# Kernel tuning notes

Measured on AMD Instinct MI355X. Metric: run time of the kernel, lower is better.

The kernel has to match this reference:

```python
"""Hybrid bidirectional encoder block: parallel head groups (Hymba-style) of an FNet Fourier mixer and a bidirectional RWKV-7 time mixer, then a SwiGLU FFN, each sub-layer with DeepNorm post-LayerNorm.

Inputs: x (BATCH, SEQ, D_MODEL) float32 plus per-layer parameters stacked on a leading DEPTH axis.
Output: (BATCH, SEQ, D_MODEL).
"""
import jax, jax.numpy as jnp
from jax import lax

D_MODEL = 2048
BATCH = 8
SEQ = 2048
DEPTH = 1

MIX_WIDTH = D_MODEL
FOURIER_WIDTH = D_MODEL // 4
FOURIER_GROUPS = 4
FOURIER_GROUP_DIM = FOURIER_WIDTH // FOURIER_GROUPS
RWKV_WIDTH = MIX_WIDTH - FOURIER_WIDTH
RWKV_HEAD_DIM = 64
RWKV_HEADS = RWKV_WIDTH // RWKV_HEAD_DIM
DECAY_LORA = 64
ICLR_LORA = 64
GATE_LORA = 224
D_FF = -(-8 * D_MODEL // (3 * 256)) * 256
ALPHA = (2.0 * DEPTH) ** 0.25
BETA = (8.0 * DEPTH) ** -0.25
LN_EPS = 1e-5
GN_EPS = 64e-5

F_OFF = 0
R_OFF = F_OFF + FOURIER_WIDTH
K_OFF = R_OFF + RWKV_WIDTH
V_OFF = K_OFF + RWKV_WIDTH
G_OFF = V_OFF + RWKV_WIDTH
WF_OFF = G_OFF + GATE_LORA
WB_OFF = WF_OFF + DECAY_LORA
AF_OFF = WB_OFF + DECAY_LORA
AB_OFF = AF_OFF + ICLR_LORA
IN_COLS = AB_OFF + ICLR_LORA
SHIFT_COLS = IN_COLS - R_OFF


def _layernorm(x, g, b):
    xf = x.astype(jnp.float32)
    mu = jnp.mean(xf, -1, keepdims=True)
    var = jnp.mean(jnp.square(xf - mu), -1, keepdims=True)
    return ((xf - mu) * lax.rsqrt(var + LN_EPS)).astype(x.dtype) * g + b


def _centred_shift(p):
    z = jnp.zeros_like(p[:, :1])
    prev = jnp.concatenate([z, p[:, :-1]], axis=1)
    nxt = jnp.concatenate([p[:, 1:], z], axis=1)
    return 0.5 * (prev + nxt)


def _fourier_mixer(u):
    B, S, _ = u.shape
    ug = u.reshape(B, S, FOURIER_GROUPS, FOURIER_GROUP_DIM).astype(jnp.float32)
    f = jnp.fft.fft2(ug, axes=(1, 3), norm="ortho").real
    return f.reshape(B, S, FOURIER_WIDTH).astype(u.dtype)


def _wkv_scan(r, w, k, v, a, b):
    Bn, H2, N = r.shape[1:]

    def step(state, inp):
        r_t, w_t, k_t, v_t, a_t, b_t = inp
        sa = jnp.einsum('bhij,bhj->bhi', state, a_t)
        state = (state * w_t[:, :, None, :] + sa[..., None] * b_t[:, :, None, :]
                 + v_t[..., None] * k_t[:, :, None, :])
        y_t = jnp.einsum('bhij,bhj->bhi', state, r_t)
        return state, y_t

    s0 = jnp.zeros((Bn, H2, N, N), jnp.float32)
    _, y = lax.scan(step, s0, (r, w, k, v, a, b))
    return y


def _rwkv7_bidir(p, mu_shift, w_up_f, w_up_b, w0_f, w0_b, a_up_f, a_up_b, a0_f, a0_b,
                 g_up, k_k, k_a, r_k, lnx_g, lnx_b):
    B, S, _ = p.shape
    H, N = RWKV_HEADS, RWKV_HEAD_DIM
    p = p + (_centred_shift(p) - p) * mu_shift
    o = lambda off, n: p[..., off - R_OFF: off - R_OFF + n]
    r, k, v = o(R_OFF, RWKV_WIDTH), o(K_OFF, RWKV_WIDTH), o(V_OFF, RWKV_WIDTH)
    g = jax.nn.sigmoid(o(G_OFF, GATE_LORA)) @ g_up

    def decay(wd, up, w0):
        wl = -jax.nn.softplus(-(w0 + jnp.tanh(wd) @ up)) - 0.5
        return jnp.exp(-jnp.exp(wl.astype(jnp.float32)))

    w_f = decay(o(WF_OFF, DECAY_LORA), w_up_f, w0_f)
    w_b = decay(o(WB_OFF, DECAY_LORA), w_up_b, w0_b)
    a_f = jax.nn.sigmoid(a0_f + o(AF_OFF, ICLR_LORA) @ a_up_f)
    a_b = jax.nn.sigmoid(a0_b + o(AB_OFF, ICLR_LORA) @ a_up_b)

    heads = lambda t: t.reshape(B, S, H, N)
    kk = heads(k * k_k).astype(jnp.float32)
    kk = kk / jnp.maximum(jnp.linalg.norm(kk, axis=-1, keepdims=True), 1e-12)
    k_f = k * (1.0 + (a_f - 1.0) * k_a)
    k_b = k * (1.0 + (a_b - 1.0) * k_a)

    flip = lambda t: jnp.flip(t, axis=1)
    f32 = lambda t: heads(t).astype(jnp.float32)

    def both(tf, tb):
        return jnp.swapaxes(jnp.concatenate([tf, flip(tb)], axis=2), 0, 1)

    y = _wkv_scan(both(f32(r), f32(r)), both(f32(w_f), f32(w_b)), both(f32(k_f), f32(k_b)),
                  both(f32(v), f32(v)), both(-kk, -kk),
                  both(kk * f32(a_f), kk * f32(a_b)))
    y = jnp.swapaxes(y, 0, 1)
    y = y[:, :, :H] + flip(y[:, :, H:])
    mu = jnp.mean(y, -1, keepdims=True)
    var = jnp.mean(jnp.square(y - mu), -1, keepdims=True)
    y = ((y - mu) * lax.rsqrt(var + GN_EPS)).reshape(B, S, RWKV_WIDTH).astype(p.dtype)
    y = y * lnx_g + lnx_b
    bonus = jnp.sum(heads(r) * heads(k_f + k_b) * r_k, -1, keepdims=True) * heads(v)
    return (y + bonus.reshape(B, S, RWKV_WIDTH)) * g


def setup_inputs(seed: int = 0) -> dict:
    key = jax.random.key(seed)
    ks = iter(jax.random.split(key, 32))
    L, D, RW = DEPTH, D_MODEL, RWKV_WIDTH
    nrm = lambda shape, scale: jax.random.normal(next(ks), shape, jnp.float32) * scale
    uni = lambda shape, lo, hi: jax.random.uniform(next(ks), shape, jnp.float32, lo, hi)
    x = nrm((BATCH, SEQ, D), 1.0)
    w_in = nrm((L, D, IN_COLS), D ** -0.5)
    w_in = w_in.at[:, :, V_OFF:V_OFF + RW].multiply(BETA)
    return {
        "x": x,
        "w_in": w_in,
        "mu_shift": uni((L, SHIFT_COLS), 0.0, 1.0),
        "w_up_f": nrm((L, DECAY_LORA, RW), 0.1 * DECAY_LORA ** -0.5),
        "w_up_b": nrm((L, DECAY_LORA, RW), 0.1 * DECAY_LORA ** -0.5),
        "w0_f": uni((L, RW), -5.0, 0.0),
        "w0_b": uni((L, RW), -5.0, 0.0),
        "a_up_f": nrm((L, ICLR_LORA, RW), ICLR_LORA ** -0.5),
        "a_up_b": nrm((L, ICLR_LORA, RW), ICLR_LORA ** -0.5),
        "a0_f": nrm((L, RW), 0.1),
        "a0_b": nrm((L, RW), 0.1),
        "g_up": nrm((L, GATE_LORA, RW), GATE_LORA ** -0.5),
        "k_k": 0.85 + nrm((L, RW), 0.02),
        "k_a": 1.0 + nrm((L, RW), 0.02),
        "r_k": nrm((L, RWKV_HEADS, RWKV_HEAD_DIM), 0.1),
        "lnx_g": 1.0 + nrm((L, RW), 0.02),
        "lnx_b": nrm((L, RW), 0.02),
        "w_out": nrm((L, MIX_WIDTH, D), BETA * MIX_WIDTH ** -0.5),
        "ln1_g": 1.0 + nrm((L, D), 0.02),
        "ln1_b": nrm((L, D), 0.02),
        "w_ffn_gate": nrm((L, D, D_FF), BETA * D ** -0.5),
        "w_ffn_up": nrm((L, D, D_FF), BETA * D ** -0.5),
        "w_ffn_down": nrm((L, D_FF, D), BETA * D_FF ** -0.5),
        "ln2_g": 1.0 + nrm((L, D), 0.02),
        "ln2_b": nrm((L, D), 0.02),
    }


def reference(x, w_in, mu_shift, w_up_f, w_up_b, w0_f, w0_b, a_up_f, a_up_b, a0_f, a0_b,
              g_up, k_k, k_a, r_k, lnx_g, lnx_b, w_out, ln1_g, ln1_b,
              w_ffn_gate, w_ffn_up, w_ffn_down, ln2_g, ln2_b):
    for l in range(DEPTH):
        proj = jnp.einsum('bsd,dc->bsc', x, w_in[l])
        y_fourier = _fourier_mixer(proj[..., F_OFF:R_OFF])
        y_rwkv = _rwkv7_bidir(proj[..., R_OFF:], mu_shift[l], w_up_f[l], w_up_b[l],
                              w0_f[l], w0_b[l], a_up_f[l], a_up_b[l], a0_f[l], a0_b[l],
                              g_up[l], k_k[l], k_a[l], r_k[l], lnx_g[l], lnx_b[l])
        mix = jnp.einsum('bsc,cd->bsd', jnp.concatenate([y_fourier, y_rwkv], -1), w_out[l])
        h = _layernorm(ALPHA * x + mix, ln1_g[l], ln1_b[l])
        ff = jax.nn.silu(h @ w_ffn_gate[l]) * (h @ w_ffn_up[l])
        x = _layernorm(ALPHA * h + ff @ w_ffn_down[l], ln2_g[l], ln2_b[l])
    return x
```

## Files before the change

### kernel.hip

```cpp
#include <hip/hip_runtime.h>
#include <hip/hip_cooperative_groups.h>
#include <cstdio>
#include <cstdint>
namespace cg = cooperative_groups;

#ifndef N_LAUNCH_MODE
#define N_LAUNCH_MODE 1
#endif

#define LAS __attribute__((address_space(3)))
typedef unsigned short bf16_t;
typedef short bf16x8 __attribute__((ext_vector_type(8)));
typedef float f32x4 __attribute__((ext_vector_type(4)));
typedef float f32x2 __attribute__((ext_vector_type(2)));
typedef unsigned u32x4 __attribute__((ext_vector_type(4)));
typedef unsigned u32x2 __attribute__((ext_vector_type(2)));

constexpr int NTOK = 16384, DM = 2048, SEQ = 2048, NB = 8;
constexpr int INP = 5632;
constexpr int RW = 1536, NH = 24;
constexpr int R_OFF = 512, K_OFF = 2048, V_OFF = 3584, G_OFF = 5120;
constexpr int DFF = 5632;
constexpr float ALPHA = 1.189207115002721f;
constexpr float LN_EPS = 1e-5f, GN_EPS = 64e-5f;
// ... 86 lines not shown
};

struct EpiBf16 {
    static constexpr bool PERM = true;
    bf16_t* O; int ldc;
    __device__ __forceinline__ void operator()(const f32x4 (&acc)[2][2][4][2], const Unit& u, int wr, int wc, int fr, int fq) const {
        const int row0 = u.pm * BM + wr * 64 + fr, col0 = u.pn * BM + wc * 32 + 8 * fq;
#pragma unroll
        for (int ai = 0; ai < 2; ++ai)
#pragma unroll
            for (int m = 0; m < 4; ++m) { bf16_t* rowp = O + (size_t)(row0 + ai * HALF + m * 16) * ldc + col0;
#pragma unroll
                for (int bj = 0; bj < 2; ++bj) { const f32x4 v0 = acc[ai][bj][m][0], v1 = acc[ai][bj][m][1];
                    u32x4 w; w.x = cvt_pk_bf16(v0[0], v0[1]); w.y = cvt_pk_bf16(v0[2], v0[3]); w.z = cvt_pk_bf16(v1[0], v1[1]); w.w = cvt_pk_bf16(v1[2], v1[3]);
                    *(u32x4*)(rowp + bj * HALF) = w; } }
    }
};
struct EpiLora {
    static constexpr bool PERM = true;
    bf16_t* O; const float* bias; int qoff;
    __device__ __forceinline__ void operator()(const f32x4 (&acc)[2][2][4][2], const Unit& u, int wr, int wc, int fr, int fq) const {
        const int q = u.pn / 6 + qoff, cb = (u.pn % 6) * BM + wc * 32 + 8 * fq;
        const int row0 = u.pm * BM + wr * 64 + fr;
        bf16_t* base = O + (size_t)q * OUT5_STRIDE + cb;
        const float* bp = bias + (q & 3) * RW + cb;
        const float sc = (q < 2) ? -0.6065306597126334f : 1.0f;
#pragma unroll
        for (int ai = 0; ai < 2; ++ai)
#pragma unroll
            for (int m = 0; m < 4; ++m) { bf16_t* rowp = base + (size_t)(row0 + ai * HALF + m * 16) * RW;
#pragma unroll
                for (int bj = 0; bj < 2; ++bj) { f32x4 v0 = acc[ai][bj][m][0], v1 = acc[ai][bj][m][1];
                    if (q < 4) { const f32x4 c0 = *(const f32x4*)(bp + bj * HALF), c1 = *(const f32x4*)(bp + bj * HALF + 4);
#pragma unroll
                        for (int j = 0; j < 4; ++j) { v0[j] = sc * sigmoidf_(v0[j] + c0[j]); v1[j] = sc * sigmoidf_(v1[j] + c1[j]); } }
                    u32x4 w; w.x = cvt_pk_bf16(v0[0], v0[1]); w.y = cvt_pk_bf16(v0[2], v0[3]); w.z = cvt_pk_bf16(v1[0], v1[1]); w.w = cvt_pk_bf16(v1[2], v1[3]);
                    *(u32x4*)(rowp + bj * HALF) = w; }
                asm volatile("" ::: "memory"); }
    }
};
struct EpiCdft {
    static constexpr bool PERM = true;
    bf16_t* O;
    __device__ __forceinline__ void operator()(const f32x4 (&acc)[2][2][4][2], const Unit& u, int wr, int wc, int fr, int fq) const {
        const int row0 = u.pm * BM + wr * 64 + fr, tok0 = u.pn * BM + wc * 32 + 8 * fq;
        const int b = tok0 >> 11, pos0 = tok0 & 2047;
#pragma unroll
        for (int ai = 0; ai < 2; ++ai)
#pragma unroll
            for (int m = 0; m < 4; ++m) { const int mm = row0 + ai * HALF + m * 16, part = mm >> 9, np = mm & 511;
                bf16_t* rowp = O + ((size_t)(b * 512 + np) * 4096 + part * 2048 + pos0);
#pragma unroll
                for (int bj = 0; bj < 2; ++bj) { const f32x4 v0 = acc[ai][bj][m][0], v1 = acc[ai][bj][m][1];
                    u32x4 w; w.x = cvt_pk_bf16(v0[0], v0[1]); w.y = cvt_pk_bf16(v0[2], v0[3]); w.z = cvt_pk_bf16(v1[0], v1[1]); w.w = cvt_pk_bf16(v1[2], v1[3]);
                    *(u32x4*)(rowp + bj * HALF) = w; } }
    }
};
struct EpiResF32 {
    static constexpr bool PERM = false;
    float* C; const float* res;
    __device__ __forceinline__ void operator()(const f32x4 (&acc)[2][2][4][2], const Unit& u, int wr, int wc, int fr, int fq) const {
        const int row0 = u.pm * BM + wr * 64 + fr, col0 = u.pn * BM + wc * 32 + 4 * fq;
#pragma unroll
        for (int ai = 0; ai < 2; ++ai)
#pragma unroll
            for (int m = 0; m < 4; ++m) { const size_t off = (size_t)(row0 + ai * HALF + m * 16) * DM + col0;
#pragma unroll
                for (int bj = 0; bj < 2; ++bj)
#pragma unroll
                    for (int n = 0; n < 2; ++n) { const f32x4 rs = *(const f32x4*)(res + off + bj * HALF + n * 16); *(f32x4*)(C + off + bj * HALF + n * 16) = acc[ai][bj][m][n] + ALPHA * rs; }
                asm volatile("" ::: "memory"); }
    }
};
struct EpiResToBf16 {
    static constexpr bool PERM = true;
    bf16_t* O; const float* res;
    __device__ __forceinline__ void operator()(const f32x4 (&acc)[2][2][4][2], const Unit& u, int wr, int wc, int fr, int fq) const {
        const int row0 = u.pm * BM + wr * 64 + fr, col0 = u.pn * BM + wc * 32 + 8 * fq;
#pragma unroll
        for (int ai = 0; ai < 2; ++ai)
#pragma unroll
            for (int m = 0; m < 4; ++m) { const size_t off = (size_t)(row0 + ai * HALF + m * 16) * DM + col0;
#pragma unroll
                for (int bj = 0; bj < 2; ++bj) { const f32x4 r0 = *(const f32x4*)(res + off + bj * HALF), r1 = *(const f32x4*)(res + off + bj * HALF + 4);
                    const f32x4 v0 = acc[ai][bj][m][0] + ALPHA * r0, v1 = acc[ai][bj][m][1] + ALPHA * r1;
                    u32x4 w; w.x = cvt_pk_bf16(v0[0], v0[1]); w.y = cvt_pk_bf16(v0[2], v0[3]); w.z = cvt_pk_bf16(v1[0], v1[1]); w.w = cvt_pk_bf16(v1[2], v1[3]);
                    *(u32x4*)(O + off + bj * HALF) = w; }
                asm volatile("" ::: "memory"); }
    }
};
struct EpiResBfToBf {
    static constexpr bool PERM = true;
    bf16_t* O; const bf16_t* res;
    __device__ __forceinline__ void operator()(const f32x4 (&acc)[2][2][4][2], const Unit& u, int wr, int wc, int fr, int fq) const {
        const int row0 = u.pm * BM + wr * 64 + fr, col0 = u.pn * BM + wc * 32 + 8 * fq;
#pragma unroll
        for (int ai = 0; ai < 2; ++ai)
#pragma unroll
            for (int m = 0; m < 4; ++m) { const size_t off = (size_t)(row0 + ai * HALF + m * 16) * DM + col0;
#pragma unroll
                for (int bj = 0; bj < 2; ++bj) { const u32x4 rb = *(const u32x4*)(res + off + bj * HALF);
                    const f32x4 r0 = {__uint_as_float(rb.x << 16), __uint_as_float(rb.x & 0xffff0000u), __uint_as_float(rb.y << 16), __uint_as_float(rb.y & 0xffff0000u)};
                    const f32x4 r1 = {__uint_as_float(rb.z << 16), __uint_as_float(rb.z & 0xffff0000u), __uint_as_float(rb.w << 16), __uint_as_float(rb.w & 0xffff0000u)};
                    const f32x4 v0 = acc[ai][bj][m][0] + ALPHA * r0, v1 = acc[ai][bj][m][1] + ALPHA * r1;
                    u32x4 w; w.x = cvt_pk_bf16(v0[0], v0[1]); w.y = cvt_pk_bf16(v0[2], v0[3]); w.z = cvt_pk_bf16(v1[0], v1[1]); w.w = cvt_pk_bf16(v1[2], v1[3]);
                    *(u32x4*)(O + off + bj * HALF) = w; }
                asm volatile("" ::: "memory"); }
    }
};
struct EpiResBf16 {
    static constexpr bool PERM = false;
    float* C; const bf16_t* res;
    __device__ __forceinline__ void operator()(const f32x4 (&acc)[2][2][4][2], const Unit& u, int wr, int wc, int fr, int fq) const {
        const int row0 = u.pm * BM + wr * 64 + fr, col0 = u.pn * BM + wc * 32 + 4 * fq;
#pragma unroll
        for (int ai = 0; ai < 2; ++ai)
#pragma unroll
            for (int m = 0; m < 4; ++m) { const size_t off = (size_t)(row0 + ai * HALF + m * 16) * DM + col0;
#pragma unroll
                for (int bj = 0; bj < 2; ++bj)
#pragma unroll
                    for (int n = 0; n < 2; ++n) { const u32x2 rb = *(const u32x2*)(res + off + bj * HALF + n * 16);
                        const f32x4 rs = {__uint_as_float(rb.x << 16), __uint_as_float(rb.x & 0xffff0000u), __uint_as_float(rb.y << 16), __uint_as_float(rb.y & 0xffff0000u)};
                        *(f32x4*)(C + off + bj * HALF + n * 16) = acc[ai][bj][m][n] + ALPHA * rs; }
                asm volatile("" ::: "memory"); }
    }
};
struct EpiSwiglu {
    static constexpr bool PERM = true;
    bf16_t* O;
    __device__ __forceinline__ void operator()(const f32x4 (&acc)[2][2][4][2], const Unit& u, int wr, int wc, int fr, int fq) const {
        const int row0 = u.pm * BM + wr * 64 + fr, col0 = u.pn * HALF + wc * 32 + 8 * fq;
#pragma unroll
        for (int ai = 0; ai < 2; ++ai)
#pragma unroll
            for (int m = 0; m < 4; ++m) { bf16_t* rowp = O + (size_t)(row0 + ai * HALF + m * 16) * DFF + col0;
                f32x4 o0, o1;
#pragma unroll
                for (int j = 0; j < 4; ++j) { const float g0 = acc[ai][0][m][0][j], g1 = acc[ai][0][m][1][j];
                    o0[j] = g0 * sigmoidf_(g0) * acc[ai][1][m][0][j]; o1[j] = g1 * sigmoidf_(g1) * acc[ai][1][m][1][j]; }
                u32x4 w; w.x = cvt_pk_bf16(o0[0], o0[1]); w.y = cvt_pk_bf16(o0[2], o0[3]); w.z = cvt_pk_bf16(o1[0], o1[1]); w.w = cvt_pk_bf16(o1[2], o1[3]);
                *(u32x4*)rowp = w; }
    }
};

template <class Epi, class Sched>
__device__ __forceinline__ void gemm_phase(LAS unsigned char* lds, const int K, const int lda, const int ldb, const Sched& S, const Epi& E) {
    const int tid = threadIdx.x, wid = __builtin_amdgcn_readfirstlane(tid >> 6), lane = tid & 63, wr = wid >> 2, wc = wid & 3, fr = lane & 15, fq = lane >> 4;
    const int nt = K / BK;
    unsigned voffA[2], voffB[2];
#pragma unroll
    for (int i = 0; i < 2; ++i) { int R, C; stage_rc(tid * 16 + i * 8192, R, C); const int Rb = Epi::PERM ? ((R & ~31) + perm32(R & 31)) : R;
        voffA[i] = (unsigned)(R * lda + C) * 2u; voffB[i] = (unsigned)(Rb * ldb + C) * 2u; }
    const size_t kstep = (size_t)(BK * 2);
    const size_t hstepA = (size_t)HALF * lda * 2, hstepB = (size_t)HALF * ldb * 2;
    const unsigned ldsw = (unsigned)wid * 1024u;
    const int aoff = lds_byte(wr * 64 + fr, fq * 8), boff = lds_byte(wc * 32 + fr, fq * 8);
#define PG8_SA(b, h) (((b) * 2 + (h)) * HTB)
#define PG8_SB(b, h) ((4 + (b) * 2 + (h)) * HTB)
#define PG8_STAGE(bufoff, gbase, voff) do { _Pragma("unroll") for (int _i = 0; _i < 2; ++_i) \
        __builtin_amdgcn_global_load_lds((const unsigned*)((const char*)(gbase) + (voff)[_i]), (LAS unsigned*)(lds + (bufoff) + ldsw + _i * 8192), 16, 0, 0); } while (0)
#define PG8_LDA(dst, b, h) do { _Pragma("unroll") for (int m = 0; m < 4; ++m) _Pragma("unroll") for (int k = 0; k < 2; ++k) dst[m][k] = *(const LAS bf16x8*)(lds + PG8_SA(b, h) + aoff + m * 2048 + k * 1024); } while (0)
#define PG8_LDB(dst, b, h) do { _Pragma("unroll") for (int n = 0; n < 2; ++n) _Pragma("unroll") for (int k = 0; k < 2; ++k) dst[n][k] = *(const LAS bf16x8*)(lds + PG8_SB(b, h) + boff + n * 2048 + k * 1024); } while (0)
#define PG8_MMA(ai, bj, At, Bt) do { __builtin_amdgcn_s_setprio(1); _Pragma("unroll") for (int m = 0; m < 4; ++m) _Pragma("unroll") for (int n = 0; n < 2; ++n) _Pragma("unroll") for (int k = 0; k < 2; ++k) \
        acc[ai][bj][m][n] = __builtin_amdgcn_mfma_f32_16x16x32_bf16(Bt[n][k], At[m][k], acc[ai][bj][m][n], 0, 0, 0); __builtin_amdgcn_s_setprio(0); } while (0)
#define PG8_WAIT_V(n) asm volatile("s_waitcnt vmcnt(" #n ")" ::: "memory")
#define PG8_WAIT_L(n) asm volatile("s_waitcnt lgkmcnt(" #n ")" ::: "memory")
#define PG8_BAR __builtin_amdgcn_s_barrier()
#define PG8_SCHED __builtin_amdgcn_sched_barrier(0)
    Unit cur, nxt; int ui = 0;
    if (!S.next(0, cur)) return;
    f32x4 acc[2][2][4][2];
#pragma unroll
    for (int a = 0; a < 2; ++a)
#pragma unroll
        for (int b = 0; b < 2; ++b)
#pragma unroll
            for (int m = 0; m < 4; ++m)
#pragma unroll
                for (int n = 0; n < 2; ++n) acc[a][b][m][n] = (f32x4){0.f, 0.f, 0.f, 0.f};
    bf16x8 At[4][2], B0[2][2], B1[2][2];
    const char* cA = S.pa(cur); const char* cB = S.pb(cur);
    PG8_STAGE(PG8_SB(0, 0), cB, voffB); PG8_STAGE(PG8_SB(0, 1), cB + hstepB, voffB); PG8_STAGE(PG8_SA(0, 0), cA, voffA); PG8_STAGE(PG8_SA(0, 1), cA + hstepA, voffA);
    if (wr == 1) PG8_BAR;
    PG8_WAIT_V(2); PG8_BAR;
    PG8_STAGE(PG8_SB(1, 0), cB + kstep, voffB); PG8_STAGE(PG8_SA(1, 0), cA + kstep, voffA); PG8_STAGE(PG8_SB(1, 1), cB + hstepB + kstep, voffB);
    PG8_WAIT_V(6); PG8_BAR;
    for (;;) {
        const bool has_next = S.next(ui + 1, nxt);
        const char* nA = has_next ? S.pa(nxt) : cA; const char* nB = has_next ? S.pb(nxt) : cB;
        for (int t = 0; t < nt; t += 2) {
            const bool last = (t == nt - 2);
            const char* a1 = cA + (size_t)(t + 1) * kstep;
            const char* a2 = last ? nA : cA + (size_t)(t + 2) * kstep; const char* b2 = last ? nB : cB + (size_t)(t + 2) * kstep;
            const char* a3 = a2 + kstep; const char* b3 = b2 + kstep;
            PG8_LDB(B0, 0, 0); PG8_LDB(B1, 0, 1); PG8_SCHED; PG8_LDA(At, 0, 0); PG8_STAGE(PG8_SA(1, 1), a1 + hstepA, voffA);
            PG8_WAIT_V(8); PG8_WAIT_L(0); PG8_BAR; PG8_MMA(0, 0, At, B0); PG8_MMA(0, 1, At, B1); PG8_BAR; PG8_SCHED;
            PG8_LDA(At, 0, 1); PG8_STAGE(PG8_SB(0, 0), b2, voffB); PG8_STAGE(PG8_SB(0, 1), b2 + hstepB, voffB); PG8_STAGE(PG8_SA(0, 0), a2, voffA);
            PG8_WAIT_V(8); PG8_WAIT_L(0); PG8_BAR; PG8_MMA(1, 0, At, B0); PG8_MMA(1, 1, At, B1); PG8_BAR; PG8_SCHED;
            PG8_LDB(B0, 1, 0); PG8_LDB(B1, 1, 1); PG8_SCHED; PG8_LDA(At, 1, 0); PG8_STAGE(PG8_SA(0, 1), a2 + hstepA, voffA);
            PG8_WAIT_V(8); PG8_WAIT_L(0); PG8_BAR; PG8_MMA(0, 0, At, B0); PG8_MMA(0, 1, At, B1); PG8_BAR; PG8_SCHED;
            PG8_LDA(At, 1, 1); PG8_STAGE(PG8_SB(1, 0), b3, voffB); PG8_STAGE(PG8_SB(1, 1), b3 + hstepB, voffB); PG8_STAGE(PG8_SA(1, 0), a3, voffA);
            PG8_WAIT_V(8); PG8_WAIT_L(0); PG8_BAR; PG8_MMA(1, 0, At, B0); PG8_MMA(1, 1, At, B1); PG8_BAR; PG8_SCHED;
        }
        if (wr == 0) PG8_BAR;
        E(acc, cur, wr, wc, fr, fq);
        if (!has_next) break;
#pragma unroll
        for (int a = 0; a < 2; ++a)
#pragma unroll
            for (int b = 0; b < 2; ++b)
#pragma unroll
                for (int m = 0; m < 4; ++m)
#pragma unroll
                    for (int n = 0; n < 2; ++n) acc[a][b][m][n] = (f32x4){0.f, 0.f, 0.f, 0.f};
        cur = nxt; cA = nA; cB = nB; ++ui;
        if (wr == 1) PG8_BAR;
    }
    PG8_WAIT_V(0);
    PG8_BAR;
#undef PG8_SA
#undef PG8_SB
#undef PG8_STAGE
#undef PG8_LDA
#undef PG8_LDB
#undef PG8_MMA
#undef PG8_WAIT_V
#undef PG8_WAIT_L
#undef PG8_BAR
#undef PG8_SCHED
}
}

template <int MODE> __device__ __forceinline__ void tr_item(const float* W, int K, int N, bf16_t* WT, int ldd, LAS float* scr, int item, int lane) {
    const int nblk = N / 32, kb = item / nblk, nb = item % nblk, k0 = 64 * kb, n0 = 32 * nb;
    float tv[32];
#pragma unroll
    for (int i = 0; i < 32; ++i) tv[i] = W[(size_t)(k0 + 2 * i + (lane >> 5)) * N + n0 + (lane & 31)];
#pragma unroll
    for (int i = 0; i < 32; ++i) scr[(2 * i + (lane >> 5)) * 33 + (lane & 31)] = tv[i];
    LDS_WAIT();
    const int c = lane & 7;
#pragma unroll
    for (int j = 0; j < 4; ++j) { const int n = n0 + (lane >> 3) + 8 * j; const LAS float* s = scr + (8 * c) * 33 + (n - n0);
        u32x4 o; o.x = cvt_pk_bf16(s[0 * 33], s[1 * 33]); o.y = cvt_pk_bf16(s[2 * 33], s[3 * 33]); o.z = cvt_pk_bf16(s[4 * 33], s[5 * 33]); o.w = cvt_pk_bf16(s[6 * 33], s[7 * 33]);
        const int dr = (MODE == 0) ? n : (256 * (n >> 7) + (MODE == 2 ? 128 : 0) + (n & 127));
        *(u32x4*)(WT + (size_t)dr * ldd + k0 + 8 * c) = o; }
    LDS_WAIT();
}

struct Ctx {
    const Args& a; LAS unsigned char* lds; int lane, wave, bid, G, gw, NGW, gtid, GT;
    __device__ __forceinline__ Ctx(const Args& a_, LAS unsigned char* l) : a(a_), lds(l), lane(threadIdx.x & 63), wave(__builtin_amdgcn_readfirstlane(threadIdx.x >> 6)), bid(blockIdx.x), G(gridDim.x),
        gw(blockIdx.x * 8 + wave), NGW(gridDim.x * 8), gtid(blockIdx.x * 512 + threadIdx.x), GT(gridDim.x * 512) {}
};

__device__ __forceinline__ void phase0(const Ctx& c) {
    const float* x = c.a.in[0];
    bf16_t* xb = (bf16_t*)(c.a.ws + WS_XB);
    for (size_t i0 = c.gtid; i0 < (size_t)NTOK * DM / 8; i0 += (size_t)4 * c.GT) {
        f32x4 p[4], q[4];
#pragma unroll
        for (int u = 0; u < 4; ++u) { const size_t i = i0 + (size_t)u * c.GT; p[u] = ((const f32x4*)x)[2 * i]; q[u] = ((const f32x4*)x)[2 * i + 1]; }
#pragma unroll
        for (int u = 0; u < 4; ++u) { const size_t i = i0 + (size_t)u * c.GT;
            u32x4 o; o.x = cvt_pk_bf16(p[u][0], p[u][1]); o.y = cvt_pk_bf16(p[u][2], p[u][3]); o.z = cvt_pk_bf16(q[u][0], q[u][1]); o.w = cvt_pk_bf16(q[u][2], q[u][3]); ((u32x4*)xb)[i] = o; } }
    LAS float* scr = (LAS float*)(c.lds + c.wave * 16384);
    bf16_t* wint = (bf16_t*)(c.a.ws + WS_WINT);
    for (int it = c.gw; it < 32 * 175; it += c.NGW) tr_item<0>(c.a.in[1], DM, 5600, wint, DM, scr, it, c.lane);
    for (int i = c.gtid; i < 32 * DM / 8; i += c.GT) ((u32x4*)(wint + (size_t)5600 * DM))[i] = (u32x4){0u, 0u, 0u, 0u};
}

__device__ __forceinline__ void phase2(const Ctx& c) {
    const bf16_t* proj = (const bf16_t*)(c.a.ws + WS_PROJ);
    bf16_t* al = (bf16_t*)((unsigned char*)c.a.out + DO_ALORA);
    const float* mu = c.a.in[2];
    for (int i = c.gtid; i < NTOK * 64; i += c.GT) { const int tok = i >> 6, g = i & 63, t = tok & (SEQ - 1);
        u32x4 w = {0u, 0u, 0u, 0u};
        if (g < 60) { const int col = (g < 32) ? (5344 + 8 * g) : (G_OFF + 8 * (g - 32));
            const bf16_t* p0 = proj + (size_t)tok * INP + col; const bf16_t* pp = t > 0 ? p0 - INP : p0; const bf16_t* pn = t < SEQ - 1 ? p0 + INP : p0;
            const float fp = t > 0 ? 1.0f : 0.0f, fn = t < SEQ - 1 ? 1.0f : 0.0f;
            float x0[8], x1[8], x2[8], o[8];
            { const u32x4 w0 = *(const u32x4*)p0, w1 = *(const u32x4*)pp, w2 = *(const u32x4*)pn;
#pragma unroll
              for (int e = 0; e < 4; ++e) { x0[2 * e] = __uint_as_float(w0[e] << 16); x0[2 * e + 1] = __uint_as_float(w0[e] & 0xffff0000u); x1[2 * e] = __uint_as_float(w1[e] << 16); x1[2 * e + 1] = __uint_as_float(w1[e] & 0xffff0000u);
                  x2[2 * e] = __uint_as_float(w2[e] << 16); x2[2 * e + 1] = __uint_as_float(w2[e] & 0xffff0000u); } }
            const f32x4 m0 = *(const f32x4*)(mu + col - 512), m1 = *(const f32x4*)(mu + col - 512 + 4);
#pragma unroll
            for (int e = 0; e < 8; ++e) { const float s = x0[e] + (0.5f * (x1[e] * fp + x2[e] * fn) - x0[e]) * (e < 4 ? m0[e] : m1[e - 4]);
                o[e] = (g < 16) ? (1.0f - 2.0f * __builtin_amdgcn_rcpf(1.0f + __expf(2.0f * s))) : (g < 32) ? s : sigmoidf_(s); }
            w.x = cvt_pk_bf16(o[0], o[1]); w.y = cvt_pk_bf16(o[2], o[3]); w.z = cvt_pk_bf16(o[4], o[5]); w.w = cvt_pk_bf16(o[6], o[7]); }
        ((u32x4*)al)[i] = w; }
}
__device__ __forceinline__ void phase1_fill(const Args& a, LAS unsigned char* lds, int idx, int n) {
    const int lane = threadIdx.x & 63, wave = __builtin_amdgcn_readfirstlane(threadIdx.x >> 6), gtid = idx * 512 + threadIdx.x, GT = n * 512, gw = idx * 8 + wave, NGW = n * 8;
    LAS float* T = (LAS float*)(lds + 131072);
    for (int m = threadIdx.x; m < 2048; m += 512) T[m] = cospif((float)m * (1.0f / 1024.0f)) * 0.022097086912079608f;
    __syncthreads();
    bf16_t* dm = (bf16_t*)(a.ws + WS_DFTM);
    for (int i = gtid; i < 2048 * 4096 / 8; i += GT) { const int sp = i >> 9, k0 = (i & 511) * 8; float v[8];
#pragma unroll
        for (int j = 0; j < 8; ++j) { const int k = k0 + j; v[j] = T[(sp * (k & 2047) + (k < 2048 ? 0 : 512)) & 2047]; }
        u32x4 o; o.x = cvt_pk_bf16(v[0], v[1]); o.y = cvt_pk_bf16(v[2], v[3]); o.z = cvt_pk_bf16(v[4], v[5]); o.w = cvt_pk_bf16(v[6], v[7]); ((u32x4*)dm)[i] = o; }
    __syncthreads();
    bf16_t* wlt = (bf16_t*)(a.ws + WS_WLT);
    for (int i = gtid; i < 6144 * 128; i += GT) { const int n = i >> 7, k = i & 127, q = n / RW, ch = n % RW; float v = 0.f;
        if ((k >> 6) == (q & 1)) { const float* up = (q == 0) ? a.in[3] : (q == 1) ? a.in[4] : (q == 2) ? a.in[7] : a.in[8]; v = up[(size_t)(k & 63) * RW + ch]; }
        wlt[i] = f2bf(v); }
    bf16_t* wgt = (bf16_t*)(a.ws + WS_WLT + 2 * MiB);
    for (int i = gtid; i < 1536 * 256; i += GT) { const int ch = i >> 8, k = i & 255; wgt[i] = f2bf(k < 224 ? a.in[11][(size_t)k * RW + ch] : 0.f); }
    { float* bs = (float*)(a.ws + WS_BIAS);
      for (int i = gtid; i < RW; i += GT) { bs[i] = a.in[5][i]; bs[RW + i] = a.in[6][i]; bs[2 * RW + i] = a.in[9][i]; bs[3 * RW + i] = a.in[10][i]; } }
    bf16_t* cd = (bf16_t*)(a.ws + WS_CDFT);
    for (int i = gtid; i < 1024 * 512; i += GT) { const int m = i >> 9, k = i & 511, part = m >> 9, g = (m >> 7) & 3, cp = m & 127, g2 = k >> 7, cc = k & 127; float v = 0.f;
        if (g == g2) { const float ang = (float)((cc * cp) & 127) * (1.0f / 64.0f); v = (part ? sinpif(ang) : cospif(ang)) * 0.08838834764831845f; }
        cd[i] = f2bf(v); }
    LAS float* scr = (LAS float*)(lds + wave * 16384);
    for (int it = gw; it < 32 * 64; it += NGW) tr_item<0>(a.in[17], DM, DM, (bf16_t*)(a.ws + WS_WOUTT), DM, scr, it, lane);
}

typedef short bf16x4 __attribute__((ext_vector_type(4)));
constexpr int YBUF = 64 * 144;
constexpr int RS = 136, RS2 = 40;
constexpr int SL_AT = 0, SL_RT = 2176, SL_BT = 4352, SL_TT = 4352, SL_KT = 6528, SL_BH = 8704, SL_KH = 11264, SL_V = 13824, SL_WT = 16384, SLOT = 16640;
__device__ __forceinline__ bf16x4 cvt4(const f32x4 v) { u32x2 w; w.x = cvt_pk_bf16(v[0], v[1]); w.y = cvt_pk_bf16(v[2], v[3]); return __builtin_bit_cast(bf16x4, w); }
__device__ __forceinline__ bf16x8 cat8(const bf16x4 lo, const bf16x4 hi) { return __builtin_shufflevector(lo, hi, 0, 1, 2, 3, 4, 5, 6, 7); }
__device__ __forceinline__ f32x4 mfma16(const bf16x4 a, const bf16x4 b, const f32x4 c) { return __builtin_amdgcn_mfma_f32_16x16x16bf16_1k(a, b, c, 0, 0, 0); }
__device__ __forceinline__ f32x4 mfma32(const bf16x8 a, const bf16x8 b, const f32x4 c) { return __builtin_amdgcn_mfma_f32_16x16x32_bf16(a, b, c, 0, 0, 0); }

__device__ __forceinline__ void scan2_phase(const Args& a, LAS unsigned char* lds) {
    const int bid = blockIdx.x; if (bid >= 192) return;
    const int lane = threadIdx.x & 63, wave = __builtin_amdgcn_readfirstlane(threadIdx.x >> 6), dir = wave >> 2, ws = wave & 3;
    const int b = bid / NH, h = bid % NH, ch = h * 64 + lane, fr = lane & 15, g = lane >> 4, i0 = 16 * ws;
    LAS unsigned char* base = lds + dir * (4 * SLOT);
    const float kk_ = a.in[12][ch], ka_ = a.in[13][ch];
    const float mur = a.in[2][R_OFF - 512 + ch], muk = a.in[2][K_OFF - 512 + ch], muv = a.in[2][V_OFF - 512 + ch];
    const unsigned char* P = a.ws + WS_PROJ + (size_t)b * SEQ * INP * 2;
    const unsigned char* LW = a.ws + WS_OUT5 + ((size_t)dir * OUT5_STRIDE + (size_t)b * SEQ * RW) * 2;
    const unsigned char* AI = a.ws + WS_OUT5 + ((size_t)(2 + dir) * OUT5_STRIDE + (size_t)b * SEQ * RW) * 2;
    const unsigned voK = (unsigned)(K_OFF + ch) * 2u, voC = (unsigned)ch * 2u;
    const long sP = dir ? -(long)(INP * 2) : (long)(INP * 2), sL = dir ? -(long)(RW * 2) : (long)(RW * 2);
    bf16_t* Y = (bf16_t*)((unsigned char*)a.out + DO_Y) + (size_t)b * SEQ * RW + h * 64;
    LAS unsigned char* ybuf = lds + 8 * SLOT + dir * YBUF;
    f32x4 St[4];
#pragma unroll
    for (int jt = 0; jt < 4; ++jt) St[jt] = (f32x4){0.f, 0.f, 0.f, 0.f};
    unsigned rru[18], kru[18], vru[18], lwu[16], aiu[16];
#define LDU16(base, boff) ((unsigned)(*(const bf16_t*)((base) + (boff))))
#define SCAN_LOAD_RAW(cidx) do { \
        const int t0_ = dir ? (SEQ - 16 * (cidx)) : (16 * (cidx) - 1), l0_ = dir ? (SEQ - 1 - 16 * (cidx)) : (16 * (cidx)); \
        const unsigned char* bP_ = P + (long)t0_ * (INP * 2); const unsigned char* bL_ = LW + (long)l0_ * (RW * 2); const unsigned char* bA_ = AI + (long)l0_ * (RW * 2); \
        _Pragma("unroll") for (int i = 0; i < 18; ++i) { const unsigned char* rb = bP_ + sP * i; \
            rru[i] = LDU16(rb, voK - (K_OFF - R_OFF) * 2); kru[i] = LDU16(rb, voK); vru[i] = LDU16(rb, voK + (V_OFF - K_OFF) * 2); } \
        _Pragma("unroll") for (int i = 0; i < 16; ++i) { lwu[i] = LDU16(bL_ + sL * i, voC); aiu[i] = LDU16(bA_ + sL * i, voC); } } while (0)
    SCAN_LOAD_RAW(ws);
    constexpr int NG = SEQ / 64;
#define SCAN_WRITE_OUT(Gw) do { _Pragma("unroll") for (int q = 0; q < 2; ++q) { const int tl = 16 * ws + (lane >> 3) + 8 * q, tau = 64 * (Gw) + tl, t = dir ? (SEQ - 1 - tau) : tau; \
            u32x4* yp = (u32x4*)(Y + (size_t)t * RW + (lane & 7) * 8); \
            u32x4 w = *(const LAS u32x4*)(ybuf + tl * 144 + (lane & 7) * 16); \
            if ((Gw) >= NG / 2) { const u32x4 o = *yp; \
                _Pragma("unroll") for (int e = 0; e < 4; ++e) w[e] = cvt_pk_bf16(__uint_as_float(w[e] << 16) + __uint_as_float(o[e] << 16), __uint_as_float(w[e] & 0xffff0000u) + __uint_as_float(o[e] & 0xffff0000u)); } \
            *yp = w; } } while (0)
    for (int I = 0; I < 2 * NG + 1; ++I) {
        const int ph = I - dir;
        if (ph >= 0 && ph < 2 * NG) {
        const int G = ph >> 1;
        LAS unsigned char* slot = base + ws * SLOT;
        if ((ph & 1) == 0) {
        if (G > 0) SCAN_WRITE_OUT(G - 1);
        {
            float rr[18], kr[18], vr[18], lwv[16], aiv[16];
            { const int cidx = 4 * G + ws;
#pragma unroll
              for (int i = 0; i < 18; ++i) { const unsigned m = (i == 0) ? ((cidx == 0) ? 0u : 0xffffffffu) : (i == 17) ? ((cidx == SEQ / 16 - 1) ? 0u : 0xffffffffu) : 0xffffffffu;
                  rr[i] = __uint_as_float((rru[i] << 16) & m); kr[i] = __uint_as_float((kru[i] << 16) & m); vr[i] = __uint_as_float((vru[i] << 16) & m); }
#pragma unroll
              for (int i = 0; i < 16; ++i) { lwv[i] = __uint_as_float(lwu[i] << 16); aiv[i] = __uint_as_float(aiu[i] << 16); } }
            float E[17], Ei[16]; E[0] = 1.0f;
            { float Lc = 0.f;
#pragma unroll
              for (int tt = 0; tt < 16; ++tt) { Lc += lwv[tt] * 1.4426950408889634f; E[tt + 1] = __builtin_amdgcn_exp2f(Lc); Ei[tt] = __builtin_amdgcn_exp2f(-Lc); } }
            const float ET = E[16];
            float bh[16], kh[16], vv[16];
#pragma unroll
            for (int tp = 0; tp < 16; tp += 2) {
                float av[2], bv[2], kv[2], rv[2];
#pragma unroll
                for (int u = 0; u < 2; ++u) { const int tt = tp + u;
                    const float r = rr[tt + 1] + (0.5f * (rr[tt] + rr[tt + 2]) - rr[tt + 1]) * mur;
                    const float k = kr[tt + 1] + (0.5f * (kr[tt] + kr[tt + 2]) - kr[tt + 1]) * muk;
                    const float v = vr[tt + 1] + (0.5f * (vr[tt] + vr[tt + 2]) - vr[tt + 1]) * muv;
                    const float ai = aiv[tt];
                    const float kkr = k * kk_; const float n2 = wave_sum_dpp(kkr * kkr);
                    const float kk = kkr * rsqrtf(fmaxf(n2, 1e-24f));
                    const float kd = k * (1.0f + (ai - 1.0f) * ka_);
                    const float bt = kk * ai * Ei[tt], kt = kd * Ei[tt];
                    av[u] = -kk * E[tt]; bv[u] = bt; kv[u] = kt; rv[u] = r * E[tt + 1];
                    bh[tt] = bt * ET; kh[tt] = kt * ET; vv[tt] = v; }
                const unsigned wa = cvt_pk_bf16(av[0], av[1]), wb = cvt_pk_bf16(bv[0], bv[1]), wk = cvt_pk_bf16(kv[0], kv[1]), wr_ = cvt_pk_bf16(rv[0], rv[1]);
                *(LAS bf16_t*)(slot + SL_AT + tp * RS + lane * 2) = (bf16_t)(wa & 0xffffu); *(LAS bf16_t*)(slot + SL_AT + (tp + 1) * RS + lane * 2) = (bf16_t)(wa >> 16);
                *(LAS bf16_t*)(slot + SL_BT + tp * RS + lane * 2) = (bf16_t)(wb & 0xffffu); *(LAS bf16_t*)(slot + SL_BT + (tp + 1) * RS + lane * 2) = (bf16_t)(wb >> 16);
                *(LAS bf16_t*)(slot + SL_KT + tp * RS + lane * 2) = (bf16_t)(wk & 0xffffu); *(LAS bf16_t*)(slot + SL_KT + (tp + 1) * RS + lane * 2) = (bf16_t)(wk >> 16);
                *(LAS bf16_t*)(slot + SL_RT + tp * RS + lane * 2) = (bf16_t)(wr_ & 0xffffu); *(LAS bf16_t*)(slot + SL_RT + (tp + 1) * RS + lane * 2) = (bf16_t)(wr_ >> 16);
            }
#pragma unroll
            for (int q = 0; q < 4; ++q) { u32x2 w0, w1, w2;
                w0.x = cvt_pk_bf16(bh[4 * q + 0], bh[4 * q + 1]); w0.y = cvt_pk_bf16(bh[4 * q + 2], bh[4 * q + 3]);
                w1.x = cvt_pk_bf16(kh[4 * q + 0], kh[4 * q + 1]); w1.y = cvt_pk_bf16(kh[4 * q + 2], kh[4 * q + 3]);
                w2.x = cvt_pk_bf16(vv[4 * q + 0], vv[4 * q + 1]); w2.y = cvt_pk_bf16(vv[4 * q + 2], vv[4 * q + 3]);
                *(LAS u32x2*)(slot + SL_BH + lane * RS2 + q * 8) = w0; *(LAS u32x2*)(slot + SL_KH + lane * RS2 + q * 8) = w1; *(LAS u32x2*)(slot + SL_V + lane * RS2 + q * 8) = w2; }
            *(LAS float*)(slot + SL_WT + lane * 4) = ET;
        }
        if (G + 1 < SEQ / 64) SCAN_LOAD_RAW(4 * (G + 1) + ws);
        LDS_WAIT(); __builtin_amdgcn_wave_barrier();
        {
            bf16x8 fa[2], fb[2], fk[2], frr[2];
#pragma unroll
            for (int m = 0; m < 2; ++m) { const int off = fr * RS + (32 * m + 8 * g) * 2;
                fa[m] = cat8(*(const LAS bf16x4*)(slot + SL_AT + off), *(const LAS bf16x4*)(slot + SL_AT + off + 8)); fb[m] = cat8(*(const LAS bf16x4*)(slot + SL_BT + off), *(const LAS bf16x4*)(slot + SL_BT + off + 8));
                fk[m] = cat8(*(const LAS bf16x4*)(slot + SL_KT + off), *(const LAS bf16x4*)(slot + SL_KT + off + 8)); frr[m] = cat8(*(const LAS bf16x4*)(slot + SL_RT + off), *(const LAS bf16x4*)(slot + SL_RT + off + 8)); }
            const f32x4 z4 = {0.f, 0.f, 0.f, 0.f};
            f32x4 aP = mfma32(fa[1], fb[1], mfma32(fa[0], fb[0], z4));
            f32x4 aPT = mfma32(fb[1], fa[1], mfma32(fb[0], fa[0], z4));
            f32x4 aKa = mfma32(fk[1], fa[1], mfma32(fk[0], fa[0], z4));
            f32x4 aBr = mfma32(fb[1], frr[1], mfma32(fb[0], frr[0], z4));
            f32x4 aKr = mfma32(fk[1], frr[1], mfma32(fk[0], frr[0], z4));
            f32x4 aU;
#pragma unroll
            for (int jj = 0; jj < 4; ++jj) { const int rw = 4 * g + jj;
                aP[jj] = (fr < rw) ? aP[jj] : 0.f; aPT[jj] = (rw < fr) ? aPT[jj] : 0.f; aKa[jj] = (rw < fr) ? aKa[jj] : 0.f;
                aBr[jj] = (rw <= fr) ? aBr[jj] : 0.f; aKr[jj] = (rw <= fr) ? aKr[jj] : 0.f; aU[jj] = aPT[jj] + ((rw == fr) ? 1.0f : 0.f); }
            const bf16x4 pP = cvt4(aP), pPT = cvt4(aPT);
            const f32x4 aP2 = mfma16(pPT, pP, z4), aPT2 = mfma16(pP, pPT, z4);
            const bf16x4 pP2 = cvt4(aP2), pPT2 = cvt4(aPT2);
            aU = mfma16(pP2, cvt4(aU), aU);
            const f32x4 aP4 = mfma16(pPT2, pP2, z4), aPT4 = mfma16(pP2, pPT2, z4);
            const bf16x4 pP4 = cvt4(aP4), pPT4 = cvt4(aPT4);
            aU = mfma16(pP4, cvt4(aU), aU);
            const f32x4 aP8 = mfma16(pPT4, pP4, z4);
            aU = mfma16(cvt4(aP8), cvt4(aU), aU);
            *(LAS bf16x4*)(slot + SL_TT + 0 * 512 + lane * 8) = cvt4(aU);
            *(LAS bf16x4*)(slot + SL_TT + 1 * 512 + lane * 8) = cvt4(aKa);
            *(LAS bf16x4*)(slot + SL_TT + 2 * 512 + lane * 8) = cvt4(aBr);
            *(LAS bf16x4*)(slot + SL_TT + 3 * 512 + lane * 8) = cvt4(aKr);
        }
        } else {
        for (int cc = 0; cc < 4; ++cc) {
            const LAS unsigned char* sl = base + cc * SLOT;
            bf16x8 Af[2], Rf[2], BK[4]; f32x4 wt[4];
#pragma unroll
            for (int m = 0; m < 2; ++m) { const int off = fr * RS + (32 * m + 4 * g) * 2;
                Af[m] = cat8(*(const LAS bf16x4*)(sl + SL_AT + off), *(const LAS bf16x4*)(sl + SL_AT + off + 32));
                Rf[m] = cat8(*(const LAS bf16x4*)(sl + SL_RT + off), *(const LAS bf16x4*)(sl + SL_RT + off + 32)); }
#pragma unroll
            for (int jt = 0; jt < 4; ++jt) { const int off = (16 * jt + fr) * RS2 + 8 * g;
                BK[jt] = cat8(*(const LAS bf16x4*)(sl + SL_BH + off), *(const LAS bf16x4*)(sl + SL_KH + off));
                wt[jt] = *(const LAS f32x4*)(sl + SL_WT + (16 * jt + 4 * g) * 4); }
            const bf16x4 tU = *(const LAS bf16x4*)(sl + SL_TT + 0 * 512 + lane * 8), tKa = *(const LAS bf16x4*)(sl + SL_TT + 1 * 512 + lane * 8);
            const bf16x4 tBr = *(const LAS bf16x4*)(sl + SL_TT + 2 * 512 + lane * 8), tKr = *(const LAS bf16x4*)(sl + SL_TT + 3 * 512 + lane * 8);
            const bf16x4 Vf = *(const LAS bf16x4*)(sl + SL_V + (i0 + fr) * RS2 + 8 * g);
            const bf16x8 B01 = cat8(cvt4(St[0]), cvt4(St[1])), B23 = cat8(cvt4(St[2]), cvt4(St[3]));
            const f32x4 z4 = {0.f, 0.f, 0.f, 0.f};
            f32x4 X = mfma32(Af[0], B01, z4); X = mfma32(Af[1], B23, X); X = mfma16(tKa, Vf, X);
            const f32x4 SA = mfma16(tU, cvt4(X), z4);
            const bf16x8 BSV = cat8(cvt4(SA), Vf);
            f32x4 Yv = mfma32(Rf[0], B01, z4); Yv = mfma32(Rf[1], B23, Yv); Yv = mfma32(cat8(tBr, tKr), BSV, Yv);
#pragma unroll
            for (int jt = 0; jt < 4; ++jt) St[jt] = mfma32(BK[jt], BSV, St[jt] * wt[jt]);
#pragma unroll
            for (int jj = 0; jj < 4; ++jj) *(LAS bf16_t*)(ybuf + (16 * cc + 4 * g + jj) * 144 + (i0 + fr) * 2) = f2bf(Yv[jj]);
        }
        } }
        if (I == NG || I == NG + 1) asm volatile("s_waitcnt vmcnt(0)" ::: "memory");
        RAW_BARRIER();
    }
    SCAN_WRITE_OUT(NG - 1);
    RAW_BARRIER();
#undef SCAN_WRITE_OUT
#undef SCAN_LOAD_RAW
#undef LDU16
}

__device__ __forceinline__ void unpack8(const u32x4 w, float (&f)[8]) {
#pragma unroll
    for (int i = 0; i < 4; ++i) { f[2 * i] = __uint_as_float(w[i] << 16); f[2 * i + 1] = __uint_as_float(w[i] & 0xffff0000u); }
}
__device__ __forceinline__ float sum8lanes(float v) {
    v += __builtin_bit_cast(float, __builtin_amdgcn_update_dpp(0, __builtin_bit_cast(int, v), 0xB1, 0xf, 0xf, true));
    v += __builtin_bit_cast(float, __builtin_amdgcn_update_dpp(0, __builtin_bit_cast(int, v), 0x4E, 0xf, 0xf, true));
    v += __builtin_bit_cast(float, __builtin_amdgcn_update_dpp(0, __builtin_bit_cast(int, v), 0x141, 0xf, 0xf, true));
    return v; }
__device__ __forceinline__ void post_phase(const Ctx& c) {
    if (c.gw >= 2046) return;
    const int third = c.gw % 3, cb = third * 512 + c.lane * 8;
    const bf16_t* proj = (const bf16_t*)(c.a.ws + WS_PROJ);
    const bf16_t* o5 = (const bf16_t*)(c.a.ws + WS_OUT5);
    const bf16_t* yy = (const bf16_t*)((unsigned char*)c.a.out + DO_Y);
    bf16_t* amix = (bf16_t*)(c.a.ws + WS_AMIX);
    float mur[8], muk[8], muv[8], lg[8], lb[8], ka[8], rk[8];
#pragma unroll
    for (int e = 0; e < 8; ++e) { mur[e] = c.a.in[2][R_OFF - 512 + cb + e]; muk[e] = c.a.in[2][K_OFF - 512 + cb + e]; muv[e] = c.a.in[2][V_OFF - 512 + cb + e];
        lg[e] = c.a.in[15][cb + e]; lb[e] = c.a.in[16][cb + e]; ka[e] = c.a.in[13][cb + e]; rk[e] = c.a.in[14][cb + e]; }
    for (int tok = c.gw / 3; tok < NTOK; tok += 682) {
        const int t = tok & (SEQ - 1);
        const float fp = t > 0 ? 1.0f : 0.0f, fn = t < SEQ - 1 ? 1.0f : 0.0f;
        const bf16_t* p0 = proj + (size_t)tok * INP + cb; const bf16_t* pp = t > 0 ? p0 - INP : p0; const bf16_t* pn = t < SEQ - 1 ? p0 + INP : p0;
        const u32x4 wr0 = *(const u32x4*)(p0 + R_OFF), wrp = *(const u32x4*)(pp + R_OFF), wrn = *(const u32x4*)(pn + R_OFF);
        const u32x4 wk0 = *(const u32x4*)(p0 + K_OFF), wkp = *(const u32x4*)(pp + K_OFF), wkn = *(const u32x4*)(pn + K_OFF);
        const u32x4 wv0 = *(const u32x4*)(p0 + V_OFF), wvp = *(const u32x4*)(pp + V_OFF), wvn = *(const u32x4*)(pn + V_OFF);
        const size_t e0 = (size_t)tok * RW + cb;
        const u32x4 wyy = *(const u32x4*)(yy + e0), waf = *(const u32x4*)(o5 + 2 * OUT5_STRIDE + e0), wab = *(const u32x4*)(o5 + 3 * OUT5_STRIDE + e0), wg = *(const u32x4*)(o5 + 4 * OUT5_STRIDE + e0);
        float r[8], k[8], v[8], y[8], x0[8], x1[8], x2[8];
        unpack8(wr0, x0); unpack8(wrp, x1); unpack8(wrn, x2);
#pragma unroll
        for (int e = 0; e < 8; ++e) r[e] = x0[e] + (0.5f * (x1[e] * fp + x2[e] * fn) - x0[e]) * mur[e];
        unpack8(wk0, x0); unpack8(wkp, x1); unpack8(wkn, x2);
#pragma unroll
        for (int e = 0; e < 8; ++e) k[e] = x0[e] + (0.5f * (x1[e] * fp + x2[e] * fn) - x0[e]) * muk[e];
        unpack8(wv0, x0); unpack8(wvp, x1); unpack8(wvn, x2);
#pragma unroll
        for (int e = 0; e < 8; ++e) v[e] = x0[e] + (0.5f * (x1[e] * fp + x2[e] * fn) - x0[e]) * muv[e];
        unpack8(wyy, y);
        float s = 0.f;
#pragma unroll
        for (int e = 0; e < 8; ++e) s += y[e];
        const float m = sum8lanes(s) * (1.0f / 64.0f);
        float s2 = 0.f;
#pragma unroll
        for (int e = 0; e < 8; ++e) { y[e] -= m; s2 += y[e] * y[e]; }
        const float rstd = rsqrtf(sum8lanes(s2) * (1.0f / 64.0f) + GN_EPS);
        unpack8(waf, x0); unpack8(wab, x1); unpack8(wg, x2);
        float bs = 0.f;
#pragma unroll
        for (int e = 0; e < 8; ++e) bs += r[e] * k[e] * (2.0f + (x0[e] + x1[e] - 2.0f) * ka[e]) * rk[e];
        const float bon = sum8lanes(bs);
        float o[8];
#pragma unroll
        for (int e = 0; e < 8; ++e) o[e] = (y[e] * rstd * lg[e] + lb[e] + bon * v[e]) * x2[e];
        u32x4 w; w.x = cvt_pk_bf16(o[0], o[1]); w.y = cvt_pk_bf16(o[2], o[3]); w.z = cvt_pk_bf16(o[4], o[5]); w.w = cvt_pk_bf16(o[6], o[7]);
        *(u32x4*)(amix + (size_t)tok * DM + 512 + cb) = w;
    }
}

__device__ __forceinline__ void ln_phase(const Ctx& c, float* Z, bf16_t* ZB, const float* g, const float* bta, float* O) {
    for (int row0 = c.gw; row0 < NTOK; row0 += 2 * c.NGW) {
        f32x4 v[2][8]; float s[2] = {0.f, 0.f};
#pragma unroll
        for (int u = 0; u < 2; ++u) { const f32x4* zr = (const f32x4*)(Z + (size_t)(row0 + u * c.NGW) * DM) + c.lane;
#pragma unroll
            for (int j = 0; j < 8; ++j) v[u][j] = zr[64 * j]; }
#pragma unroll
        for (int u = 0; u < 2; ++u)
#pragma unroll
            for (int j = 0; j < 8; ++j) s[u] += (v[u][j][0] + v[u][j][1]) + (v[u][j][2] + v[u][j][3]);
        float mean[2], s2[2] = {0.f, 0.f}, rstd[2];
#pragma unroll
        for (int u = 0; u < 2; ++u) mean[u] = wave_sum(s[u]) * (1.0f / DM);
#pragma unroll
        for (int u = 0; u < 2; ++u)
#pragma unroll
            for (int j = 0; j < 8; ++j) { v[u][j] = v[u][j] - mean[u]; s2[u] += (v[u][j][0] * v[u][j][0] + v[u][j][1] * v[u][j][1]) + (v[u][j][2] * v[u][j][2] + v[u][j][3] * v[u][j][3]); }
// ... 222 lines not shown
```

Measured before the change: 2.029 ms.

## Remove staggered two-direction scan pipeline and add nontemporal loads for streamed inputs

The bidirectional WKV scan loop no longer staggers the forward and backward directions across alternating prep and recurrence phases. Each 64-token chunk now runs prep, barrier, recurrence, barrier, then writes its output inline, with a single sync at the midpoint. This drops the interleaving that hid one direction's prep behind the other's recurrence, which simplifies control flow but serialises the phases. Separately, several streaming global loads (residual, weight transpose, input conversion) switch to nontemporal loads to reduce cache pollution.

```diff
diff --git a/kernel.hip b/kernel.hip
--- a/kernel.hip
+++ b/kernel.hip
@@ -192,7 +192,7 @@
 #pragma unroll
             for (int m = 0; m < 4; ++m) { const size_t off = (size_t)(row0 + ai * HALF + m * 16) * DM + col0;
 #pragma unroll
-                for (int bj = 0; bj < 2; ++bj) { const f32x4 r0 = *(const f32x4*)(res + off + bj * HALF), r1 = *(const f32x4*)(res + off + bj * HALF + 4);
+                for (int bj = 0; bj < 2; ++bj) { const f32x4 r0 = __builtin_nontemporal_load((const f32x4*)(res + off + bj * HALF)), r1 = __builtin_nontemporal_load((const f32x4*)(res + off + bj * HALF + 4));
                     const f32x4 v0 = acc[ai][bj][m][0] + ALPHA * r0, v1 = acc[ai][bj][m][1] + ALPHA * r1;
                     u32x4 w; w.x = cvt_pk_bf16(v0[0], v0[1]); w.y = cvt_pk_bf16(v0[2], v0[3]); w.z = cvt_pk_bf16(v1[0], v1[1]); w.w = cvt_pk_bf16(v1[2], v1[3]);
                     *(u32x4*)(O + off + bj * HALF) = w; }
@@ -346,7 +346,7 @@
     const int nblk = N / 32, kb = item / nblk, nb = item % nblk, k0 = 64 * kb, n0 = 32 * nb;
     float tv[32];
 #pragma unroll
-    for (int i = 0; i < 32; ++i) tv[i] = W[(size_t)(k0 + 2 * i + (lane >> 5)) * N + n0 + (lane & 31)];
+    for (int i = 0; i < 32; ++i) tv[i] = __builtin_nontemporal_load(W + (size_t)(k0 + 2 * i + (lane >> 5)) * N + n0 + (lane & 31));
 #pragma unroll
     for (int i = 0; i < 32; ++i) scr[(2 * i + (lane >> 5)) * 33 + (lane & 31)] = tv[i];
     LDS_WAIT();
@@ -371,7 +371,7 @@
     for (size_t i0 = c.gtid; i0 < (size_t)NTOK * DM / 8; i0 += (size_t)4 * c.GT) {
         f32x4 p[4], q[4];
 #pragma unroll
-        for (int u = 0; u < 4; ++u) { const size_t i = i0 + (size_t)u * c.GT; p[u] = ((const f32x4*)x)[2 * i]; q[u] = ((const f32x4*)x)[2 * i + 1]; }
+        for (int u = 0; u < 4; ++u) { const size_t i = i0 + (size_t)u * c.GT; p[u] = __builtin_nontemporal_load((const f32x4*)x + 2 * i); q[u] = __builtin_nontemporal_load((const f32x4*)x + 2 * i + 1); }
 #pragma unroll
         for (int u = 0; u < 4; ++u) { const size_t i = i0 + (size_t)u * c.GT;
             u32x4 o; o.x = cvt_pk_bf16(p[u][0], p[u][1]); o.y = cvt_pk_bf16(p[u][2], p[u][3]); o.z = cvt_pk_bf16(q[u][0], q[u][1]); o.w = cvt_pk_bf16(q[u][2], q[u][3]); ((u32x4*)xb)[i] = o; } }
@@ -464,20 +464,8 @@
             rru[i] = LDU16(rb, voK - (K_OFF - R_OFF) * 2); kru[i] = LDU16(rb, voK); vru[i] = LDU16(rb, voK + (V_OFF - K_OFF) * 2); } \
         _Pragma("unroll") for (int i = 0; i < 16; ++i) { lwu[i] = LDU16(bL_ + sL * i, voC); aiu[i] = LDU16(bA_ + sL * i, voC); } } while (0)
     SCAN_LOAD_RAW(ws);
-    constexpr int NG = SEQ / 64;
-#define SCAN_WRITE_OUT(Gw) do { _Pragma("unroll") for (int q = 0; q < 2; ++q) { const int tl = 16 * ws + (lane >> 3) + 8 * q, tau = 64 * (Gw) + tl, t = dir ? (SEQ - 1 - tau) : tau; \
-            u32x4* yp = (u32x4*)(Y + (size_t)t * RW + (lane & 7) * 8); \
-            u32x4 w = *(const LAS u32x4*)(ybuf + tl * 144 + (lane & 7) * 16); \
-            if ((Gw) >= NG / 2) { const u32x4 o = *yp; \
-                _Pragma("unroll") for (int e = 0; e < 4; ++e) w[e] = cvt_pk_bf16(__uint_as_float(w[e] << 16) + __uint_as_float(o[e] << 16), __uint_as_float(w[e] & 0xffff0000u) + __uint_as_float(o[e] & 0xffff0000u)); } \
-            *yp = w; } } while (0)
-    for (int I = 0; I < 2 * NG + 1; ++I) {
-        const int ph = I - dir;
-        if (ph >= 0 && ph < 2 * NG) {
-        const int G = ph >> 1;
+    for (int G = 0; G < SEQ / 64; ++G) {
         LAS unsigned char* slot = base + ws * SLOT;
-        if ((ph & 1) == 0) {
-        if (G > 0) SCAN_WRITE_OUT(G - 1);
         {
             float rr[18], kr[18], vr[18], lwv[16], aiv[16];
             { const int cidx = 4 * G + ws;
@@ -554,7 +542,7 @@
             *(LAS bf16x4*)(slot + SL_TT + 2 * 512 + lane * 8) = cvt4(aBr);
             *(LAS bf16x4*)(slot + SL_TT + 3 * 512 + lane * 8) = cvt4(aKr);
         }
-        } else {
+        RAW_BARRIER();
         for (int cc = 0; cc < 4; ++cc) {
             const LAS unsigned char* sl = base + cc * SLOT;
             bf16x8 Af[2], Rf[2], BK[4]; f32x4 wt[4];
@@ -580,13 +568,18 @@
 #pragma unroll
             for (int jj = 0; jj < 4; ++jj) *(LAS bf16_t*)(ybuf + (16 * cc + 4 * g + jj) * 144 + (i0 + fr) * 2) = f2bf(Yv[jj]);
         }
-        } }
-        if (I == NG || I == NG + 1) asm volatile("s_waitcnt vmcnt(0)" ::: "memory");
         RAW_BARRIER();
-    }
-    SCAN_WRITE_OUT(NG - 1);
+#pragma unroll
+        for (int q = 0; q < 2; ++q) { const int tl = 16 * ws + (lane >> 3) + 8 * q, tau = 64 * G + tl, t = dir ? (SEQ - 1 - tau) : tau;
+            u32x4* yp = (u32x4*)(Y + (size_t)t * RW + (lane & 7) * 8);
+            u32x4 w = *(const LAS u32x4*)(ybuf + tl * 144 + (lane & 7) * 16);
+            if (G >= SEQ / 128) { const u32x4 o = *yp;
+#pragma unroll
+                for (int e = 0; e < 4; ++e) w[e] = cvt_pk_bf16(__uint_as_float(w[e] << 16) + __uint_as_float(o[e] << 16), __uint_as_float(w[e] & 0xffff0000u) + __uint_as_float(o[e] & 0xffff0000u)); }
+            *yp = w; }
+        if (G == SEQ / 128 - 1) { asm volatile("s_waitcnt vmcnt(0)" ::: "memory"); RAW_BARRIER(); }
+    }
     RAW_BARRIER();
-#undef SCAN_WRITE_OUT
 #undef SCAN_LOAD_RAW
 #undef LDU16
 }
```

Result: faster. 1.967 ms (-3.0%).
